# Kernel tuning notes

Hardware: AMD Instinct MI355X
Metric: run time of the kernel (lower is better)

## Reference

```python
import jax
import jax.numpy as jnp
from jax import lax
import numpy as np

D_MODEL = 1024
BATCH = 16
SEQ = 256
DEPTH = 4
DEC_BATCH = 4
DEC_SEQ = 1024

GRID_W = 64
N_EVEN = (DEPTH + 1) // 2
N_ODD = DEPTH // 2
N_MOD = 6
D_FF = 4 * D_MODEL
EPS = 1e-6

SSD_HEADS = 16
SSD_HEADDIM = 64
D_SSD = SSD_HEADS * SSD_HEADDIM
SSD_GROUPS = 4
D_STATE = 128
SSD_CONV_CH = D_SSD + 2 * SSD_GROUPS * D_STATE
IN_SSD = D_SSD + SSD_CONV_CH + 2 * SSD_HEADS
SSD_CHUNK = 64

RWKV_HEADS = 16
RWKV_HEAD = 64
D_RWKV = RWKV_HEADS * RWKV_HEAD
DECAY_LORA = 64
AAA_LORA = 64
GATE_LORA = 128
IN_RWKV = 3 * D_RWKV + 2 * DECAY_LORA + 2 * AAA_LORA + GATE_LORA
RWKV_LN_EPS = 64e-5

GLA_HEADS = 4
GLA_DK = 128
GLA_DV = 256
GLA_GATE_RANK = 16
GLA_TAU = 16.0
GLA_CHUNK = 16
IN_GLA = 2 * GLA_HEADS * GLA_DK + 2 * GLA_HEADS * GLA_DV + 2 * GLA_GATE_RANK

ML_HEADS = 4
ML_DK = 128
ML_DV = 256
ML_CHUNK = 64
IN_ML = 2 * ML_HEADS * ML_DK + 2 * ML_HEADS * ML_DV + 4 * ML_HEADS

IN_AB = IN_SSD + IN_RWKV
IN_CD = IN_GLA + IN_ML
D_MIX_AB = D_SSD + D_RWKV
D_MIX_CD = GLA_HEADS * GLA_DV + ML_HEADS * ML_DV


def rmsnorm(x, g):
    xf = x.astype(jnp.float32)
    y = xf * lax.rsqrt(jnp.mean(xf * xf, axis=-1, keepdims=True) + EPS)
    return y.astype(x.dtype) * g


def head_rmsnorm(x, g, n_heads):
    shp = x.shape
    y = rmsnorm(x.reshape(shp[:-1] + (n_heads, shp[-1] // n_heads)), g.reshape(n_heads, -1))
    return y.reshape(shp)


def head_layernorm(x, w, b, n_heads):
    shp = x.shape
    xf = x.reshape(shp[:-1] + (n_heads, shp[-1] // n_heads)).astype(jnp.float32)
    mu = jnp.mean(xf, axis=-1, keepdims=True)
    var = jnp.mean(jnp.square(xf - mu), axis=-1, keepdims=True)
    y = ((xf - mu) * lax.rsqrt(var + RWKV_LN_EPS)).reshape(shp).astype(x.dtype)
    return y * w + b


def short_conv(x, w, b, grid_rows):
    bsz, t, ch = x.shape
    w = w.astype(x.dtype)
    if grid_rows is None:
        y = lax.conv_general_dilated(x, w[1][:, None, :], (1,), 'SAME',
                                     dimension_numbers=('NWC', 'WIO', 'NWC'), feature_group_count=ch)
    else:
        y = lax.conv_general_dilated(x.reshape(bsz, grid_rows, GRID_W, ch), w[:, :, None, :], (1, 1), 'SAME',
                                     dimension_numbers=('NHWC', 'HWIO', 'NHWC'), feature_group_count=ch)
        y = y.reshape(bsz, t, ch)
    return y + b


def token_shift(x):
    xp = jnp.pad(x, ((0, 0), (1, 1), (0, 0)))
    return 0.5 * (xp[:, :-2] + xp[:, 2:])


def chunked_linear_scan(q, k, v, log_a, s0, chunk):
    out_dtype = v.dtype
    f32 = jnp.float32
    bsz, nh, t, _ = q.shape
    dv = v.shape[-1]
    nc = t // chunk
    q, k, v, la = (u.astype(f32).reshape(bsz, nh, nc, chunk, -1) for u in (q, k, v, log_a))
    b = jnp.cumsum(la, axis=3)
    b_last = b[:, :, :, -1:]
    causal = jnp.tril(jnp.ones((chunk, chunk), dtype=bool))
    if la.shape[-1] == 1:
        b0 = b[..., 0]
        seg = b0[..., :, None] - b0[..., None, :]
        dec = jnp.where(causal, jnp.exp(jnp.where(causal, seg, 0.0)), 0.0)
        scores = jnp.einsum('bhntk,bhnsk->bhnts', q, k) * dec
    else:
        cm = causal[:, :, None]
        seg = b[:, :, :, :, None, :] - b[:, :, :, None, :, :]
        dec = jnp.where(cm, jnp.exp(jnp.where(cm, seg, 0.0)), 0.0)
        scores = jnp.einsum('bhntk,bhnsk,bhntsk->bhnts', q, k, dec)
    o_intra = jnp.einsum('bhnts,bhnsv->bhntv', scores, v)
    ds = jnp.einsum('bhnsk,bhnsv->bhnkv', k * jnp.exp(b_last - b), v)
    g = jnp.exp(b_last[:, :, :, 0])

    def step(s, inp):
        g_c, ds_c = inp
        return g_c[..., None] * s + ds_c, s

    s_fin, s_start = lax.scan(step, s0.astype(f32), (jnp.moveaxis(g, 2, 0), jnp.moveaxis(ds, 2, 0)))
    s_start = jnp.moveaxis(s_start, 0, 2)
    o_inter = jnp.einsum('bhntk,bhnkv->bhntv', q * jnp.exp(b), s_start)
    o = (o_intra + o_inter).reshape(bsz, nh, t, dv)
    return o.astype(out_dtype), s_fin.astype(out_dtype)


def chunked_mlstm(q, k, v, i_pre, log_f, c0, n0, m0, chunk):
    out_dtype = v.dtype
    f32 = jnp.float32
    bsz, nh, t, _ = q.shape
    dv = v.shape[-1]
    nc = t // chunk
    q, k, v = (u.astype(f32).reshape(bsz, nh, nc, chunk, -1) for u in (q, k, v))
    ig, lf = (u.astype(f32).reshape(bsz, nh, nc, chunk) for u in (i_pre, log_f))
    b = jnp.cumsum(lf, axis=-1)
    causal = jnp.tril(jnp.ones((chunk, chunk), dtype=bool))
    dmat = jnp.where(causal, b[..., :, None] - b[..., None, :] + ig[..., None, :], -jnp.inf)
    lw_tail = b[..., -1:] - b + ig
    m_loc = jnp.max(lw_tail, axis=-1)
    w_tail = jnp.exp(lw_tail - m_loc[..., None])
    dc = jnp.einsum('bhns,bhnsk,bhnsv->bhnkv', w_tail, k, v)
    dn = jnp.einsum('bhns,bhnsk->bhnk', w_tail, k)
    g = b[..., -1]

    def step(carry, inp):
        c_s, n_s, m_s = carry
        g_c, ml_c, dc_c, dn_c = inp
        m_new = jnp.maximum(g_c + m_s, ml_c)
        a_old = jnp.exp(g_c + m_s - m_new)
        a_new = jnp.exp(ml_c - m_new)
        c_n = a_old[..., None, None] * c_s + a_new[..., None, None] * dc_c
        n_n = a_old[..., None] * n_s + a_new[..., None] * dn_c
        return (c_n, n_n, m_new), (c_s, n_s, m_s)

    xs = tuple(jnp.moveaxis(u, 2, 0) for u in (g, m_loc, dc, dn))
    (c_f, n_f, m_f), (c_st, n_st, m_st) = lax.scan(step, (c0.astype(f32), n0.astype(f32), m0.astype(f32)), xs)
    c_st, n_st, m_st = (jnp.moveaxis(u, 0, 2) for u in (c_st, n_st, m_st))
    m_inter = b + m_st[..., None]
    m_t = jnp.maximum(m_inter, jnp.max(dmat, axis=-1))
    w_inter = jnp.exp(m_inter - m_t)
    s_qk = jnp.einsum('bhntk,bhnsk->bhnts', q, k) * jnp.exp(dmat - m_t[..., None])
    num = jnp.einsum('bhnts,bhnsv->bhntv', s_qk, v) + w_inter[..., None] * jnp.einsum('bhntk,bhnkv->bhntv', q, c_st)
    den = jnp.sum(s_qk, axis=-1) + w_inter * jnp.einsum('bhntk,bhnk->bhnt', q, n_st)
    h = num / jnp.maximum(jnp.abs(den), jnp.exp(-m_t))[..., None]
    return h.reshape(bsz, nh, t, dv).astype(out_dtype), (c_f.astype(out_dtype), n_f.astype(out_dtype), m_f.astype(out_dtype))


def rwkv7_scan(r, log_w, k, v, kk, a, s0):
    out_dtype = v.dtype
    xs = tuple(jnp.moveaxis(u.astype(jnp.float32), 1, 0) for u in (r, log_w, k, v, kk, a))

    def step(s, inp):
        r_t, lw_t, k_t, v_t, kk_t, a_t = inp
        s_kk = jnp.einsum('bhvk,bhk->bhv', s, kk_t)
        s = (s * jnp.exp(lw_t)[:, :, None, :] - s_kk[..., None] * (kk_t * a_t)[:, :, None, :]
             + v_t[..., None] * k_t[:, :, None, :])
        return s, jnp.einsum('bhvk,bhk->bhv', s, r_t)

    s_fin, ys = lax.scan(step, s0.astype(jnp.float32), xs)
    return jnp.moveaxis(ys, 0, 1).astype(out_dtype), s_fin.astype(out_dtype)


def mixer_ab(h, s_ssd, s_rwkv, grid_rows, p):
    bsz, t, _ = h.shape
    proj = h @ p['w_in']
    ssd_in, rw_in = proj[..., :IN_SSD], proj[..., IN_SSD:]

    z = ssd_in[..., :D_SSD]
    xbc = jax.nn.silu(short_conv(ssd_in[..., D_SSD:D_SSD + SSD_CONV_CH], p['ssd_conv_w'], p['ssd_conv_b'], grid_rows))
    dt_raw = ssd_in[..., D_SSD + SSD_CONV_CH:].reshape(bsz, t, 2, SSD_HEADS)
    xs = xbc[..., :D_SSD].reshape(bsz, t, SSD_HEADS, SSD_HEADDIM)
    bc = xbc[..., D_SSD:].reshape(bsz, t, 2, SSD_GROUPS, D_STATE)
    rep = SSD_HEADS // SSD_GROUPS
    b_h = jnp.repeat(bc[:, :, 0], rep, axis=2)
    c_h = jnp.repeat(bc[:, :, 1], rep, axis=2)
    dt = jax.nn.softplus(dt_raw.astype(jnp.float32) + p['ssd_dt_bias'])
    log_a = dt * -jnp.exp(p['ssd_a_log'].astype(jnp.float32))
    q = c_h.transpose(0, 2, 1, 3)
    v = xs.transpose(0, 2, 1, 3)
    ys, ss = [], []
    for d in range(2):
        k = (b_h * dt[:, :, d, :, None]).transpose(0, 2, 1, 3)
        la = log_a[:, :, d].transpose(0, 2, 1)[..., None]
        args = (q, k, v, la) if d == 0 else tuple(jnp.flip(u, 2) for u in (q, k, v, la))
        y, s = chunked_linear_scan(*args, s_ssd[:, d], SSD_CHUNK)
        ys.append(y if d == 0 else jnp.flip(y, 2))
        ss.append(s)
    y_ssd = (ys[0] + ys[1]).transpose(0, 2, 1, 3) + xs * p['ssd_d'][:, None]
    y_ssd = rmsnorm(y_ssd.reshape(bsz, t, D_SSD) * jax.nn.silu(z), p['ssd_norm'])

    rw = rw_in + p['rwkv_mu'] * (token_shift(rw_in) - rw_in)
    o4 = 3 * D_RWKV + 2 * DECAY_LORA
    o5 = o4 + 2 * AAA_LORA
    r, k, v, wd, ad, gd = jnp.split(rw, [D_RWKV, 2 * D_RWKV, 3 * D_RWKV, o4, o5], axis=-1)
    wd = wd.reshape(bsz, t, 2, DECAY_LORA)
    ad = ad.reshape(bsz, t, 2, AAA_LORA)
    w_pre = (p['rwkv_w0'] + jnp.einsum('btdr,drc->btdc', jnp.tanh(wd), p['rwkv_w2'])).astype(jnp.float32)
# ... rest of the reference not shown
```

## Files before the change

kernel.hip:

```cpp
#include <hip/hip_runtime.h>
#include <hip/hip_cooperative_groups.h>
#include <cstdio>
#include <cstdint>
namespace cg = cooperative_groups;

#define LAS __attribute__((address_space(3)))
typedef unsigned short bf16_t;
typedef short bf16x8 __attribute__((ext_vector_type(8)));
typedef float f32x4 __attribute__((ext_vector_type(4)));
typedef float f32x2 __attribute__((ext_vector_type(2)));
typedef unsigned u32x4 __attribute__((ext_vector_type(4)));
typedef unsigned u32x2 __attribute__((ext_vector_type(2)));

constexpr int MTOK = 8192, DM = 1024, DFF = 4096;
constexpr int N_AB = 6560, N_AB_P = 6656, N_CD = 6192, N_CD_P = 6400;
constexpr int PROJ_LD_AB = N_AB_P, PROJ_LD_CD = N_CD_P;
constexpr int PREP_LD = 7168, LOUT_LD = 5120, LORA_K = 384, YLD = 2048;
constexpr int IN_SSD = 3104, IN_GLA = 3104;
constexpr size_t MiB = 1u << 20;
constexpr size_t WS_MOD = 0, WS_CTL = 512 * 1024, CTL_BYTES = 32768, WS_DT = 1 * MiB, WS_DA = 3 * MiB, WS_WIN = 5 * MiB, WS_WOUT = 19 * MiB, WS_WUP = 23 * MiB, WS_WDN = 31 * MiB,
                 WS_WLORA = 39 * MiB, WS_H = 41 * MiB, WS_PROJ = 57 * MiB, WS_PREP = 161 * MiB, WS_MIX = 273 * MiB, WS_MP = 305 * MiB,
                 WS_LORAA = 369 * MiB, WS_END = 375 * MiB;
constexpr size_t O_X = 0, O_SSD = 8388608, O_RWKV = 16777216, O_GLA = 20971520, O_MC = 29360128, O_MN = 37748736, O_MM = 37781504;

// ... 565 lines not shown
                *(LAS f32x4*)(LA + (16 * t4 + fr) * 128 + 16 * w + 4 * fq) = la; }
        } else if (tid < 64) {
            float ig = 0.f, la = rla;
            if (MODE == 2) { ig = rig + P.in[I_MIB][(j * 2 + dir) * 4 + h]; la = logsigmoidf_(rla + P.in[I_MFB][(j * 2 + dir) * 4 + h]); }
            float x = la;
            x += __int_as_float(__builtin_amdgcn_update_dpp(0, __float_as_int(x), 0x111, 0xF, 0xF, true));
            x += __int_as_float(__builtin_amdgcn_update_dpp(0, __float_as_int(x), 0x112, 0xF, 0xF, true));
            x += __int_as_float(__builtin_amdgcn_update_dpp(0, __float_as_int(x), 0x114, 0xF, 0xF, true));
            x += __int_as_float(__builtin_amdgcn_update_dpp(0, __float_as_int(x), 0x118, 0xF, 0xF, true));
            { const float t0 = __int_as_float(__builtin_amdgcn_readlane(__float_as_int(x), 15)), t1 = __int_as_float(__builtin_amdgcn_readlane(__float_as_int(x), 31)), t2 = __int_as_float(__builtin_amdgcn_readlane(__float_as_int(x), 47));
              const int rw = lane >> 4; x += (rw > 0 ? t0 : 0.f) + (rw > 1 ? t1 : 0.f) + (rw > 2 ? t2 : 0.f); }
            const float bl = __int_as_float(__builtin_amdgcn_readlane(__float_as_int(x), 63));
            const float kgn = MODE == 2 ? 0.08838834764831845f * __expf(ig) : 1.f;
            BV[tid] = x; IG[tid] = kgn; FV[tid] = kgn * __expf(bl - x); DTV[tid] = MODE == 0 ? rdt : 1.f;
            if (MODE == 2) { float ml = bl - x + ig;
                ml = fmaxf(ml, __int_as_float(__builtin_amdgcn_update_dpp(__float_as_int(ml), __float_as_int(ml), 0xB1, 0xF, 0xF, false)));
                ml = fmaxf(ml, __int_as_float(__builtin_amdgcn_update_dpp(__float_as_int(ml), __float_as_int(ml), 0x4E, 0xF, 0xF, false)));
                ml = fmaxf(ml, __int_as_float(__builtin_amdgcn_update_dpp(__float_as_int(ml), __float_as_int(ml), 0x141, 0xF, 0xF, false)));
                ml = fmaxf(ml, __int_as_float(__builtin_amdgcn_update_dpp(__float_as_int(ml), __float_as_int(ml), 0x140, 0xF, 0xF, false)));
                const float m01 = fmaxf(__int_as_float(__builtin_amdgcn_readlane(__float_as_int(ml), 0)), __int_as_float(__builtin_amdgcn_readlane(__float_as_int(ml), 16)));
                const float m23 = fmaxf(__int_as_float(__builtin_amdgcn_readlane(__float_as_int(ml), 32)), __int_as_float(__builtin_amdgcn_readlane(__float_as_int(ml), 48)));
                if (tid == 0) MS[0] = fmaxf(bl + MS[0], fmaxf(m01, m23)); }
        }
        __syncthreads();
        if (MODE == 1) {
            const int k = tid & 127, qd = tid >> 7; float run = 0.f;
#pragma unroll
            for (int jj = 0; jj < 16; ++jj) { run += LA[(16 * qd + jj) * 128 + k]; LA[(16 * qd + jj) * 128 + k] = run; }
            TOT[qd * 128 + k] = run;
            __syncthreads();
            if (tid < 128) TOT[4 * 128 + tid] = __expf(TOT[tid] + TOT[128 + tid] + TOT[256 + tid] + TOT[384 + tid]);
        }
        {
            float q[16], k[16]; unpack8(rq0, q); unpack8(rq1, q + 8); unpack8(rk0, k); unpack8(rk1, k + 8);
            float qs[16], ks[16];
            if (MODE == 1) { const int qd = si >> 4;
#pragma unroll
                for (int e4 = 0; e4 < 4; ++e4) { const int kk = 16 * kq + 4 * e4; const f32x4 bb = *(LAS f32x4*)(LA + si * 128 + kk), t0 = *(LAS f32x4*)(TOT + kk), t1 = *(LAS f32x4*)(TOT + 128 + kk), t2 = *(LAS f32x4*)(TOT + 256 + kk);
#pragma unroll
                    for (int e = 0; e < 4; ++e) { const float b = bb[e] + (qd > 0 ? t0[e] : 0.f) + (qd > 1 ? t1[e] : 0.f) + (qd > 2 ? t2[e] : 0.f);
                        qs[4 * e4 + e] = q[4 * e4 + e] * 0.08838834764831845f * __expf(b); ks[4 * e4 + e] = k[4 * e4 + e] * __expf(fminf(-b, 80.f)); } }
            } else { const float kgn = IG[si];
#pragma unroll
                for (int e = 0; e < 16; ++e) { qs[e] = q[e]; ks[e] = k[e] * kgn; } }
            *(LAS u32x4*)(Qs + si * CS_QLD + 16 * kq) = pack8(qs); *(LAS u32x4*)(Qs + si * CS_QLD + 16 * kq + 8) = pack8(qs + 8);
            *(LAS u32x4*)(Ks + si * CS_QLD + 16 * kq) = pack8(ks); *(LAS u32x4*)(Ks + si * CS_QLD + 16 * kq + 8) = pack8(ks + 8);
        }
        if (MODE == 1)
        {
            float kt[16];
            if (MODE == 1) { float off = 0.f; const float t0 = TOT[kx], t1 = TOT[128 + kx], t2 = TOT[256 + kx], t3 = TOT[384 + kx];
                off = (tgk > 0 ? t0 : 0.f) + (tgk > 1 ? t1 : 0.f) + (tgk > 2 ? t2 : 0.f); const float bl = (t0 + t1) + (t2 + t3);
#pragma unroll
                for (int jj = 0; jj < 16; ++jj) kt[jj] = bf2f(rkt[jj]) * __expf(bl - (LA[(16 * tgk + jj) * 128 + kx] + off));
            } else {
#pragma unroll
                for (int jj = 0; jj < 16; ++jj) kt[jj] = bf2f(rkt[jj]) * FV[16 * tgk + jj]; }
            *(LAS u32x4*)(Kt + kx * CS_SLD + 16 * tgk) = pack8(kt); *(LAS u32x4*)(Kt + kx * CS_SLD + 16 * tgk + 8) = pack8(kt + 8);
            float vt8[NVTOK];
#pragma unroll
            for (int jj = 0; jj < NVTOK; ++jj) vt8[jj] = bf2f(rvt[jj]) * (MODE == 0 ? DTV[NVTOK * tgv + jj] : 1.f);
            *(LAS u32x4*)(Vt + vx * CS_SLD + NVTOK * tgv) = pack8(vt8);
            if (NVTOK == 16) *(LAS u32x4*)(Vt + vx * CS_SLD + NVTOK * tgv + 8) = pack8(vt8 + 8);
        }
        __syncthreads();
        if (MODE != 1)
        {
            float kt[16];
            if (MODE == 1) { float off = 0.f; const float t0 = TOT[kx], t1 = TOT[128 + kx], t2 = TOT[256 + kx], t3 = TOT[384 + kx];
                off = (tgk > 0 ? t0 : 0.f) + (tgk > 1 ? t1 : 0.f) + (tgk > 2 ? t2 : 0.f); const float bl = (t0 + t1) + (t2 + t3);
#pragma unroll
                for (int jj = 0; jj < 16; ++jj) kt[jj] = bf2f(rkt[jj]) * __expf(bl - (LA[(16 * tgk + jj) * 128 + kx] + off));
            } else {
#pragma unroll
                for (int jj = 0; jj < 16; ++jj) kt[jj] = bf2f(rkt[jj]) * FV[16 * tgk + jj]; }
            *(LAS u32x4*)(Kt + kx * CS_SLD + 16 * tgk) = pack8(kt); *(LAS u32x4*)(Kt + kx * CS_SLD + 16 * tgk + 8) = pack8(kt + 8);
            float vt8[NVTOK];
#pragma unroll
            for (int jj = 0; jj < NVTOK; ++jj) vt8[jj] = bf2f(rvt[jj]) * (MODE == 0 ? DTV[NVTOK * tgv + jj] : 1.f);
            *(LAS u32x4*)(Vt + vx * CS_SLD + NVTOK * tgv) = pack8(vt8);
            if (NVTOK == 16) *(LAS u32x4*)(Vt + vx * CS_SLD + NVTOK * tgv + 8) = pack8(vt8 + 8);
        }
        if (c + 1 < nch) load_raw(c + 1);
        const int tt = w >> 1;
#pragma unroll
        for (int sj = 0; sj < 2; ++sj) { const int st = 2 * (w & 1) + sj; u32x2 wv; wv.x = 0u; wv.y = 0u;
            if (st <= tt) { f32x4 acc = (f32x4){0.f, 0.f, 0.f, 0.f};
#pragma unroll
                for (int kk = 0; kk < 4; ++kk) acc = __builtin_amdgcn_mfma_f32_16x16x32_bf16(lds_frag(Ks + (16 * st + fr) * CS_QLD + 32 * kk + 8 * fq), lds_frag(Qs + (16 * tt + fr) * CS_QLD + 32 * kk + 8 * fq), acc, 0, 0, 0);
                const int tg = 16 * tt + fr, sg = 16 * st + 4 * fq;
                if (MODE != 1) { const float bt = BV[tg]; const f32x4 bs = *(LAS f32x4*)(BV + sg);
#pragma unroll
                    for (int e = 0; e < 4; ++e) acc[e] *= __expf(fminf(bt - bs[e], 0.f)); }
#pragma unroll
                for (int e = 0; e < 4; ++e) acc[e] = (sg + e <= tg) ? acc[e] : 0.f;
                wv.x = pk2(acc[0], acc[1]); wv.y = pk2(acc[2], acc[3]); }
            *(LAS u32x2*)(Ps + (16 * tt + fr) * CS_SLD + 16 * st + 4 * fq) = wv; }
        __syncthreads();
        {
            const int tg = 16 * tt + fr; const int stp = c * 64 + tg; const int m = base + (dir ? (T - 1 - stp) : stp);
            const float ebt = MODE == 1 ? 1.f : __expf(BV[tg]);
            bf16x8 pf[2], qf[4];
#pragma unroll
            for (int ks2 = 0; ks2 < 2; ++ks2) pf[ks2] = lds_frag(Ps + tg * CS_SLD + 32 * ks2 + 8 * fq);
#pragma unroll
            for (int kk = 0; kk < 4; ++kk) qf[kk] = lds_frag(Qs + tg * CS_QLD + 32 * kk + 8 * fq);
            float rden = 1.f;
            if (MODE == 2) { f32x4 ai = (f32x4){0.f, 0.f, 0.f, 0.f}, ao = (f32x4){0.f, 0.f, 0.f, 0.f};
#pragma unroll
                for (int ks2 = 0; ks2 < 2; ++ks2) ai = __builtin_amdgcn_mfma_f32_16x16x32_bf16(lds_frag(Vt + (NV + fr) * CS_SLD + 32 * ks2 + 8 * fq), pf[ks2], ai, 0, 0, 0);
#pragma unroll
                for (int kk = 0; kk < 4; ++kk) ao = __builtin_amdgcn_mfma_f32_16x16x32_bf16(lds_frag(St + (NV + fr) * CS_QLD + 32 * kk + 8 * fq), qf[kk], ao, 0, 0, 0);
                const float den = __shfl(ai[0] + ao[0] * ebt, fr); rden = 1.f / fmaxf(fabsf(den), 1.f); }
#pragma unroll
            for (int vj = 0; vj < NVC / 2; ++vj) { const int vt = (NVC / 2) * (w & 1) + vj; f32x4 ai = (f32x4){0.f, 0.f, 0.f, 0.f}, ao = (f32x4){0.f, 0.f, 0.f, 0.f};
#pragma unroll
                for (int ks2 = 0; ks2 < 2; ++ks2) ai = __builtin_amdgcn_mfma_f32_16x16x32_bf16(lds_frag(Vt + (16 * vt + fr) * CS_SLD + 32 * ks2 + 8 * fq), pf[ks2], ai, 0, 0, 0);
#pragma unroll
                for (int kk = 0; kk < 4; ++kk) ao = __builtin_amdgcn_mfma_f32_16x16x32_bf16(lds_frag(St + (16 * vt + fr) * CS_QLD + 32 * kk + 8 * fq), qf[kk], ao, 0, 0, 0);
                u32x2 wv; wv.x = pk2((ai[0] + ao[0] * ebt) * rden, (ai[1] + ao[1] * ebt) * rden); wv.y = pk2((ai[2] + ao[2] * ebt) * rden, (ai[3] + ao[3] * ebt) * rden);
                *(u32x2*)(Y + (size_t)m * YLD + ycol0 + 16 * vt + 4 * fq) = wv; }
        }
        {
            f32x4 dec; if (MODE == 1) dec = *(LAS f32x4*)(TOT + 4 * 128 + 16 * w + 4 * fq); else { const float d = __expf(BV[63]); dec = (f32x4){d, d, d, d}; }
            bf16x8 kf[2];
#pragma unroll
            for (int ks2 = 0; ks2 < 2; ++ks2) kf[ks2] = lds_frag(Kt + (16 * w + fr) * CS_SLD + 32 * ks2 + 8 * fq);
#pragma unroll
            for (int vt = 0; vt < NVT; ++vt) { Sacc[vt] = Sacc[vt] * dec;
#pragma unroll
                for (int ks2 = 0; ks2 < 2; ++ks2) Sacc[vt] = __builtin_amdgcn_mfma_f32_16x16x32_bf16(kf[ks2], lds_frag(Vt + (16 * vt + fr) * CS_SLD + 32 * ks2 + 8 * fq), Sacc[vt], 0, 0, 0); }
        }
        __syncthreads();
#pragma unroll
        for (int vt = 0; vt < NVT; ++vt) { u32x2 wv; wv.x = pk2(Sacc[vt][0], Sacc[vt][1]); wv.y = pk2(Sacc[vt][2], Sacc[vt][3]); *(LAS u32x2*)(St + (16 * vt + fr) * CS_QLD + 16 * w + 4 * fq) = wv; }
    }
    if (s < 16) {
        float* o; int kstride; float sc = 1.f;
        if (MODE == 0) { o = P.out + O_SSD + ((size_t)((s * 2 + j) * 2 + dir) * 16 + h) * 8192; kstride = 64; }
        else { o = P.out + (MODE == 1 ? O_GLA : O_MC) + ((size_t)((s * 2 + j) * 2 + dir) * 4 + h) * 32768 + vs * NV; kstride = 256; }
        if (MODE == 2) { __syncthreads(); sc = __expf(-MS[0]); }
#pragma unroll
        for (int vt = 0; vt < NVC; ++vt)
#pragma unroll
            for (int e = 0; e < 4; ++e) o[(size_t)(16 * w + 4 * fq + e) * kstride + 16 * vt + fr] = Sacc[vt][e] * sc;
        if (MODE == 2 && vs == 0) {
            if (fr == 0) {
#pragma unroll
                for (int e = 0; e < 4; ++e) P.out[O_MN + ((size_t)((s * 2 + j) * 2 + dir) * 4 + h) * 128 + 16 * w + 4 * fq + e] = Sacc[NVT - 1][e] * sc; }
            if (tid == 0) P.out[O_MM + ((s * 2 + j) * 2 + dir) * 4 + h] = MS[0]; }
    }
}

struct RwOps { f32x4 kk0, kk1, w0, w1, kd0, kd1, ka0, ka1, r0, r1; f32x2 vv; };
__device__ __forceinline__ RwOps rw_ops(const LAS float* B, int tt, int kg, int vg) {
    const LAS float* p = B + tt * 64 + 4 * kg; RwOps o;
    o.kk0 = *(const LAS f32x4*)(p + 4096); o.kk1 = *(const LAS f32x4*)(p + 4096 + 32); o.w0 = *(const LAS f32x4*)(p + 1024); o.w1 = *(const LAS f32x4*)(p + 1024 + 32);
    o.kd0 = *(const LAS f32x4*)(p + 2048); o.kd1 = *(const LAS f32x4*)(p + 2048 + 32); o.ka0 = *(const LAS f32x4*)(p + 5120); o.ka1 = *(const LAS f32x4*)(p + 5120 + 32);
    o.r0 = *(const LAS f32x4*)(p); o.r1 = *(const LAS f32x4*)(p + 32); o.vv = *(const LAS f32x2*)(B + 3072 + tt * 64 + 2 * vg); return o;
}
__device__ __forceinline__ void rwkv_pair(const Params& P, const Ctx& C, int j, int bq, bool lng) {
    const int niter = lng ? 64 : 32; const bool act = !lng || C.tid < 256;
    const int tid = C.tid, half = tid >> 8, tl = tid & 255, kg = tl & 7, vg = tl >> 3;
    const bf16_t* PREP = (const bf16_t*)(P.ws + WS_PREP); const bf16_t* LOUT = (const bf16_t*)(P.ws + WS_PROJ);
    constexpr int BUFSZ = 6 * 1024;
    LAS float* L0 = (LAS float*)C.lds + half * 2 * BUFSZ;
    const int stt = tl >> 4, sc4 = (tl & 15) * 4;
    auto unit_of = [&](int cc, int& s, int& dir, int& h, int& lc) {
        if (lng) { s = 16 + (bq >> 5); dir = (bq >> 4) & 1; h = bq & 15; lc = cc; }
        else { const int q = 4 * bq + 2 * half + (cc >> 4); s = q >> 5; dir = (q >> 4) & 1; h = q & 15; lc = cc & 15; } };
    f32x2 S2[8];
    auto init_state = [&](int s, int dir, int h) {
        const float* s0 = s >= 16 ? P.in[I_SRWKV] + (((size_t)(((s - 16) * 2 + j) * 2 + dir) * 16 + h) * 64 + 2 * vg) * 64 : nullptr;
#pragma unroll
        for (int hh = 0; hh < 2; ++hh) { const f32x4 u0 = s0 ? *(const f32x4*)(s0 + 32 * hh + 4 * kg) : (f32x4){0.f, 0.f, 0.f, 0.f}, u1 = s0 ? *(const f32x4*)(s0 + 64 + 32 * hh + 4 * kg) : (f32x4){0.f, 0.f, 0.f, 0.f};
#pragma unroll
            for (int e = 0; e < 4; ++e) S2[hh * 4 + e] = (f32x2){u0[e], u1[e]}; } };
    u32x2 rr, rk, rv, rkk, rwl, ral; f32x4 cw0, ca0, cka;
    auto load_raw = [&](int cc) {
        int s, dir, h, lc; unit_of(cc, s, dir, h, lc);
        const int T = s < 16 ? 256 : 1024, base = s < 16 ? s * 256 : 4096 + (s - 16) * 1024;
        const int step = lc * 16 + stt; const int m = base + (dir ? (T - 1 - step) : step);
        const bf16_t* pp = PREP + (size_t)m * PREP_LD + h * 64 + sc4; const bf16_t* lo = LOUT + (size_t)m * LOUT_LD + dir * 1024 + h * 64 + sc4;
        rr = *(const u32x2*)(pp + 3072); rk = *(const u32x2*)(pp + 4096); rv = *(const u32x2*)(pp + 5120); rkk = *(const u32x2*)(pp + 6144);
        rwl = *(const u32x2*)lo; ral = *(const u32x2*)(lo + 2048);
        cw0 = *(const f32x4*)(P.in[I_W0] + (j * 2 + dir) * 1024 + h * 64 + sc4); ca0 = *(const f32x4*)(P.in[I_A0] + (j * 2 + dir) * 1024 + h * 64 + sc4); cka = *(const f32x4*)(P.in[I_KA] + j * 1024 + h * 64 + sc4);
    };
    auto write_lds = [&](LAS float* B) {
        const f32x4 r = unpack4(rr), k = unpack4(rk), v = unpack4(rv), kk = unpack4(rkk), wl = unpack4(rwl), al = unpack4(ral);
        f32x4 w, kd, kka;
#pragma unroll
        for (int e = 0; e < 4; ++e) { const float wp = cw0[e] + wl[e]; const float lw = -__expf(-softplusf_(-wp) - 0.5f); w[e] = __expf(lw);
            const float a = sigmoidf_(ca0[e] + al[e]); kd[e] = k[e] * (1.f + (a - 1.f) * cka[e]); kka[e] = kk[e] * a; }
        LAS float* p = B + stt * 64 + sc4;
        *(LAS f32x4*)(p) = r; *(LAS f32x4*)(p + 1024) = w; *(LAS f32x4*)(p + 2048) = kd; *(LAS f32x4*)(p + 3072) = v; *(LAS f32x4*)(p + 4096) = kk; *(LAS f32x4*)(p + 5120) = kka;
    };
    __syncthreads();
    if (act) { load_raw(0); write_lds(L0);
    { int s, dir, h, lc; unit_of(0, s, dir, h, lc); init_state(s, dir, h); } }
    __syncthreads();
#pragma unroll 1
    for (int cc = 0; cc < niter; ++cc) {
        if (act) {
        LAS float* B = L0 + (cc & 1) * BUFSZ;
        int s, dir, h, lc; unit_of(cc, s, dir, h, lc);
        const int T = s < 16 ? 256 : 1024, base = s < 16 ? s * 256 : 4096 + (s - 16) * 1024;
        if (cc + 1 < niter) load_raw(cc + 1);
        bf16_t* Y = (bf16_t*)(P.ws + WS_MP) + (size_t)dir * MTOK * YLD + 1024 + h * 64 + 2 * vg;
        RwOps cur = rw_ops(B, 0, kg, vg);
#pragma unroll 2
        for (int tt = 0; tt < 16; ++tt) {
            const RwOps nx = rw_ops(B, (tt + 1) & 15, kg, vg);
            const int step = lc * 16 + tt; const int m = base + (dir ? (T - 1 - step) : step);
            f32x2 da = (f32x2){0.f, 0.f}, db = (f32x2){0.f, 0.f};
#pragma unroll
            for (int e = 0; e < 4; ++e) { da = da + S2[e] * (f32x2){cur.kk0[e], cur.kk0[e]}; db = db + S2[4 + e] * (f32x2){cur.kk1[e], cur.kk1[e]}; }
            const f32x2 d2 = da + db;
            f32x2 sk2; sk2.x = row_sum8(d2.x); sk2.y = row_sum8(d2.y);
            f32x2 ya = (f32x2){0.f, 0.f}, yb = (f32x2){0.f, 0.f};
#pragma unroll
            for (int e = 0; e < 4; ++e) {
                S2[e] = S2[e] * (f32x2){cur.w0[e], cur.w0[e]} - sk2 * (f32x2){cur.ka0[e], cur.ka0[e]} + cur.vv * (f32x2){cur.kd0[e], cur.kd0[e]};
                S2[4 + e] = S2[4 + e] * (f32x2){cur.w1[e], cur.w1[e]} - sk2 * (f32x2){cur.ka1[e], cur.ka1[e]} + cur.vv * (f32x2){cur.kd1[e], cur.kd1[e]};
                ya = ya + S2[e] * (f32x2){cur.r0[e], cur.r0[e]}; yb = yb + S2[4 + e] * (f32x2){cur.r1[e], cur.r1[e]}; }
            const f32x2 y2 = ya + yb;
            const float y0 = row_sum8(y2.x), y1 = row_sum8(y2.y);
            if (kg == 0) *(unsigned*)(Y + (size_t)m * YLD) = pg8::cvt_pk_bf16(y0, y1);
            cur = nx;
        }
        const int nchU = lng ? 64 : 16;
        if (lc == nchU - 1 && s < 16) { float* o = P.out + O_RWKV + (((size_t)((s * 2 + j) * 2 + dir) * 16 + h) * 64 + 2 * vg) * 64;
#pragma unroll
            for (int hh = 0; hh < 2; ++hh) { *(f32x4*)(o + 32 * hh + 4 * kg) = (f32x4){S2[hh * 4].x, S2[hh * 4 + 1].x, S2[hh * 4 + 2].x, S2[hh * 4 + 3].x};
                *(f32x4*)(o + 64 + 32 * hh + 4 * kg) = (f32x4){S2[hh * 4].y, S2[hh * 4 + 1].y, S2[hh * 4 + 2].y, S2[hh * 4 + 3].y}; } }
        if (cc + 1 < niter) { write_lds(L0 + ((cc + 1) & 1) * BUFSZ);
            if (lc == nchU - 1) { int s2, d2_, h2, lc2; unit_of(cc + 1, s2, d2_, h2, lc2); init_state(s2, d2_, h2); } }
        }
        __syncthreads();
    }
}

__device__ __forceinline__ void scan_unit(const Params& P, const Ctx& C, int l, int type, int q) {
    const int j = l >> 1; const bool ev = (l & 1) == 0;
    if (ev) { int s, idx; if (q < 128) { s = 16 + (q >> 5); idx = q & 31; } else { const int r = q - 128; s = r >> 5; idx = r & 31; }
        chunk_scan<0>(P, C, j, s, idx >> 4, idx & 15, 0); }
    else { int s, idx; if (q < 64) { s = 16 + (q >> 4); idx = q & 15; } else { const int r = q - 64; s = r >> 4; idx = r & 15; }
        const int dir = idx >> 3, h = (idx >> 1) & 3, vs = idx & 1; if (type == 0) chunk_scan<1>(P, C, j, s, dir, h, vs); else chunk_scan<2>(P, C, j, s, dir, h, vs); }
}
__device__ __forceinline__ int queue_next(const Params& P, const Ctx& C, int l) {
    volatile LAS unsigned* qw = (volatile LAS unsigned*)(C.lds + LDS_BYTES - 16);
    __syncthreads();
    if (C.tid == 0) qw[3] = __hip_atomic_fetch_add((unsigned*)(P.ws + WS_CTL) + 6144 + 64 * l, 1u, __ATOMIC_RELAXED, __HIP_MEMORY_SCOPE_AGENT);
    __syncthreads();
    return __builtin_amdgcn_readfirstlane((int)qw[3]);
}
__device__ __forceinline__ void phase_scan(const Params& P, const Ctx& C0, int l) {
    const int G = C0.G, bid = C0.bid; const bool ev = (l & 1) == 0;
    if (ev) {
        if (G == 256) rwkv_pair(P, fresh_ctx(C0.lds), l >> 1, bid < 128 ? bid : bid - 128, bid < 128);
        else {
#pragma unroll 1
            for (int x = bid; x < 256; x += G) rwkv_pair(P, fresh_ctx(C0.lds), l >> 1, x < 128 ? x : x - 128, x < 128);
        }
#pragma unroll 1
        for (;;) { const Ctx C = fresh_ctx(C0.lds); const int x = queue_next(P, C, l); if (x >= 640) break; scan_unit(P, C, l, 0, x); }
        return;
    }
#pragma unroll 1
    for (;;) { const Ctx C = fresh_ctx(C0.lds); const int x = queue_next(P, C, l); if (x >= 640) break;
        int type, q; if (x < 128) { type = x >> 6; q = x & 63; } else { const int r = x - 128; type = r & 1; q = 64 + (r >> 1); }
        scan_unit(P, C, l, type, q); }
}

__device__ __forceinline__ void ld16(const bf16_t* p, float* o) { unpack8(*(const u32x4*)p, o); unpack8(*(const u32x4*)(p + 8), o + 8); }
__device__ __forceinline__ void ld16f(const float* p, float* o) {
#pragma unroll
    for (int q = 0; q < 4; ++q) { const f32x4 v = *(const f32x4*)(p + 4 * q); o[4 * q] = v.x; o[4 * q + 1] = v.y; o[4 * q + 2] = v.z; o[4 * q + 3] = v.w; } }
__device__ __forceinline__ void st16(bf16_t* p, const float* o) { *(u32x4*)p = pack8(o); *(u32x4*)(p + 8) = pack8(o + 8); }
struct R16 { u32x4 a, b; };
__device__ __forceinline__ R16 ldraw(const bf16_t* p) { R16 r; r.a = *(const u32x4*)p; r.b = *(const u32x4*)(p + 8); return r; }
__device__ __forceinline__ void cvt16(const R16& r, float* o) { unpack8(r.a, o); unpack8(r.b, o + 8); }
__device__ __forceinline__ void phase_post(const Params& P, const Ctx& C, int l) {
    const int j = l >> 1; const bool ev = (l & 1) == 0;
    const bf16_t* PROJ = (const bf16_t*)(P.ws + WS_PROJ); const bf16_t* PREP = (const bf16_t*)(P.ws + WS_PREP);
    const bf16_t* Y0 = (const bf16_t*)(P.ws + WS_MP); const bf16_t* Y1 = Y0 + (size_t)MTOK * YLD; bf16_t* MIX = (bf16_t*)(P.ws + WS_MIX);
    const int gw = C.bid * 8 + C.wave, NGW = C.G * 8, lane = C.lane, c0 = lane * 16;
#pragma unroll 1
    for (int m = gw; m < MTOK; m += NGW) {
        float ya[16], yb[16], t0[16], t1[16], o[16];
        if (ev) {
            const bf16_t* pp = PREP + (size_t)m * PREP_LD;
            const R16 rY0a = ldraw(Y0 + (size_t)m * YLD + c0), rY1a = ldraw(Y1 + (size_t)m * YLD + c0), rXS = ldraw(pp + c0), rSZ = ldraw(pp + 2048 + c0);
            const R16 rY0b = ldraw(Y0 + (size_t)m * YLD + 1024 + c0), rY1b = ldraw(Y1 + (size_t)m * YLD + 1024 + c0);
            const R16 rR = ldraw(pp + 3072 + c0), rK = ldraw(pp + 4096 + c0), rV = ldraw(pp + 5120 + c0), rG = ldraw(PROJ + (size_t)m * LOUT_LD + 4096 + c0);
            float pn[16], pw[16], pb[16], pk[16];
            ld16f(P.in[I_SSDN] + j * 1024 + c0, pn); ld16f(P.in[I_LNW] + j * 1024 + c0, pw); ld16f(P.in[I_LNB] + j * 1024 + c0, pb); ld16f(P.in[I_RK] + j * 1024 + c0, pk);
            cvt16(rY0a, ya); cvt16(rY1a, yb); cvt16(rXS, t0); cvt16(rSZ, t1);
            const float dsk = P.in[I_SSDD][j * 16 + (lane >> 2)]; float ss = 0.f;
#pragma unroll
            for (int e = 0; e < 16; ++e) { o[e] = (ya[e] + yb[e] + t0[e] * dsk) * t1[e]; ss += o[e] * o[e]; }
            const float rs = rsqrtf(wave_sum(ss) * (1.f / 1024.f) + 1e-6f);
#pragma unroll
            for (int e = 0; e < 16; ++e) o[e] = o[e] * rs * pn[e];
            st16(MIX + (size_t)m * 2048 + c0, o);
            cvt16(rY0b, ya); cvt16(rY1b, yb);
            float mu = 0.f;
#pragma unroll
            for (int e = 0; e < 16; ++e) { ya[e] += yb[e]; mu += ya[e]; }
            mu += __shfl_xor(mu, 1); mu += __shfl_xor(mu, 2); mu *= (1.f / 64.f);
            float var = 0.f;
#pragma unroll
            for (int e = 0; e < 16; ++e) { ya[e] -= mu; var += ya[e] * ya[e]; }
            var += __shfl_xor(var, 1); var += __shfl_xor(var, 2); var *= (1.f / 64.f);
            const float rstd = rsqrtf(var + 64e-5f);
#pragma unroll
            for (int e = 0; e < 16; ++e) o[e] = ya[e] * rstd * pw[e] + pb[e];
            cvt16(rR, ya); cvt16(rK, yb);
            float bs = 0.f;
#pragma unroll
            for (int e = 0; e < 16; ++e) bs += ya[e] * yb[e] * pk[e];
            bs += __shfl_xor(bs, 1); bs += __shfl_xor(bs, 2);
            cvt16(rV, ya); cvt16(rG, yb);
#pragma unroll
            for (int e = 0; e < 16; ++e) o[e] = (o[e] + bs * ya[e]) * yb[e];
            st16(MIX + (size_t)m * 2048 + 1024 + c0, o);
        } else {
            const bf16_t* pr = PROJ + (size_t)m * PROJ_LD_CD;
            const R16 rA0 = ldraw(Y0 + (size_t)m * YLD + c0), rB0 = ldraw(Y1 + (size_t)m * YLD + c0), rA1 = ldraw(Y0 + (size_t)m * YLD + 1024 + c0), rB1 = ldraw(Y1 + (size_t)m * YLD + 1024 + c0);
            const R16 rG0 = ldraw(pr + 2048 + c0), rG1 = ldraw(pr + IN_GLA + 2048 + c0);
            float pg[16], pm[16]; ld16f(P.in[I_GLAN] + j * 1024 + c0, pg); ld16f(P.in[I_MLN] + j * 1024 + c0, pm);
#pragma unroll
            for (int g = 0; g < 2; ++g) {
                cvt16(g == 0 ? rA0 : rA1, ya); cvt16(g == 0 ? rB0 : rB1, yb);
                float ss = 0.f;
#pragma unroll
                for (int e = 0; e < 16; ++e) { ya[e] += yb[e]; ss += ya[e] * ya[e]; }
                ss += __shfl_xor(ss, 1); ss += __shfl_xor(ss, 2); ss += __shfl_xor(ss, 4); ss += __shfl_xor(ss, 8);
                const float rs = rsqrtf(ss * (1.f / 256.f) + 1e-6f);
                cvt16(g == 0 ? rG0 : rG1, t1);
#pragma unroll
                for (int e = 0; e < 16; ++e) o[e] = ya[e] * rs * (g == 0 ? pg[e] : pm[e]) * (g == 0 ? siluf_(t1[e]) : sigmoidf_(t1[e]));
                st16(MIX + (size_t)m * 2048 + g * 1024 + c0, o);
            }
        }
    }
}

__global__ void __launch_bounds__(512, 2) hybrid_fwd(Params P) {
    extern __shared__ __attribute__((aligned(16))) unsigned char lds_raw[];
    cg::grid_group grid = cg::this_grid();
    Ctx C; C.lds = (LAS unsigned char*)lds_raw; C.tid = threadIdx.x; C.lane = C.tid & 63; C.wave = __builtin_amdgcn_readfirstlane(C.tid >> 6); C.G = gridDim.x; C.bid = blockIdx.x;
    const float* MOD = (const float*)(P.ws + WS_MOD);
    const bf16_t* H = (const bf16_t*)(P.ws + WS_H);
    if (C.tid < 4) ((volatile LAS unsigned*)(C.lds + LDS_BYTES - 16))[C.tid] = 0u;
    __syncthreads();
    const XcdBarrier xb = xcd_barrier_post((unsigned*)(P.ws + WS_CTL), (volatile LAS unsigned*)(C.lds + LDS_BYTES - 16));
    REP(1) if (PH & 1) phase_mod(P, fresh_ctx(C.lds));
    REP(2) if (PH & 2) phase_convert(P, fresh_ctx(C.lds), 0);
    if (P.ws == nullptr) grid.sync(); else GSYNC();
    if (PH & 4) phase_rows(P, fresh_ctx(C.lds), 0, nullptr, nullptr, true, P.in[I_NORMG] + 0, MOD + 0);
    GSYNC();
#pragma unroll 1
    for (int l = 0; l < 4; ++l) {
        const bool ev = (l & 1) == 0; const float* modl = MOD + (size_t)l * 5 * 6144; const float* ng = P.in[I_NORMG] + l * 4 * 1024;
        REP(8) if (PH & 8) { pg8::Gemm g{H, (const bf16_t*)(P.ws + WS_WIN), 1024, 1024, 1024}; pg8::Sched<0> S; S.init(MTOK, ev ? N_AB_P : N_CD_P, 1, 1024, C.G, C.bid);
          pg8::EpiBf16<0> E{(bf16_t*)(P.ws + WS_PROJ), ev ? PROJ_LD_AB : PROJ_LD_CD, 0}; pg8::gemm_phase(C.lds, g, S, E); }
        GSYNC();
        REP(16) if (PH & 16) { if (ev) phase_prep_even(P, fresh_ctx(C.lds), l >> 1); else phase_prep_odd(P, fresh_ctx(C.lds), l >> 1); }
        GSYNC();
        if (ev && (PH & 32)) {
            REP(32) {
            pg8::Gemm g{(const bf16_t*)(P.ws + WS_LORAA), (const bf16_t*)(P.ws + WS_WLORA), LORA_K, 128, 128}; pg8::Sched<1> S; S.init(MTOK, LOUT_LD, 1, 128, C.G, C.bid);
            pg8::EpiBf16<0> E{(bf16_t*)(P.ws + WS_PROJ), LOUT_LD, 0}; pg8::gemm_phase(C.lds, g, S, E); }
            GSYNC();
        }
        for (int rep_ = 0; rep_ < (((DUP & 64) && ev) || ((DUP & 0x4000) && !ev) ? 2 : 1); ++rep_) if (PH & 64) phase_scan(P, fresh_ctx(C.lds), l);
        GSYNC();
        REP(128) if (PH & 128) phase_post(P, fresh_ctx(C.lds), l);
        GSYNC();
        REP(256) if (PH & 256) { pg8::Gemm g{(const bf16_t*)(P.ws + WS_MIX), (const bf16_t*)(P.ws + WS_WOUT), 2048, 2048, 1024}; pg8::Sched<0> S; S.init(MTOK, 1024, 2, 1024, C.G, C.bid);
          pg8::EpiBf16<0> E{(bf16_t*)(P.ws + WS_MP), 1024, (size_t)MTOK * 1024}; pg8::gemm_phase(C.lds, g, S, E); }
        GSYNC();
        if (DUP & 512) phase_rows(P, fresh_ctx(C.lds), 1, ng + 1024, modl + 2048, true, ng + 2048, modl + 3072, true);
        if (PH & 512) phase_rows(P, fresh_ctx(C.lds), 1, ng + 1024, modl + 2048, true, ng + 2048, modl + 3072);
        GSYNC();
        REP(1024) if (PH & 1024) { pg8::Gemm g{H, (const bf16_t*)(P.ws + WS_WUP), 1024, 1024, 1024}; pg8::Sched<0> S; S.init(MTOK, 4096, 1, 1024, C.G, C.bid);
          pg8::EpiBf16<2> E{(bf16_t*)(P.ws + WS_PROJ), 4096, 0}; pg8::gemm_phase(C.lds, g, S, E); }
        GSYNC();
// ... 32 lines not shown
```

Measured before the change: 2.921 ms.

## Use idle half-block as RWKV loader and repack state along key axis

```diff
diff --git a/kernel.hip b/kernel.hip
--- a/kernel.hip
+++ b/kernel.hip
@@ -741,6 +741,8 @@
     }
 }
 
+#define LO2(q_) ((f32x2){(q_)[0], (q_)[1]})
+#define HI2(q_) ((f32x2){(q_)[2], (q_)[3]})
 struct RwOps { f32x4 kk0, kk1, w0, w1, kd0, kd1, ka0, ka1, r0, r1; f32x2 vv; };
 __device__ __forceinline__ RwOps rw_ops(const LAS float* B, int tt, int kg, int vg) {
     const LAS float* p = B + tt * 64 + 4 * kg; RwOps o;
@@ -753,18 +755,17 @@
     const int tid = C.tid, half = tid >> 8, tl = tid & 255, kg = tl & 7, vg = tl >> 3;
     const bf16_t* PREP = (const bf16_t*)(P.ws + WS_PREP); const bf16_t* LOUT = (const bf16_t*)(P.ws + WS_PROJ);
     constexpr int BUFSZ = 6 * 1024;
-    LAS float* L0 = (LAS float*)C.lds + half * 2 * BUFSZ;
+    LAS float* L0 = (LAS float*)C.lds + (lng ? 0 : half * 2 * BUFSZ);
     const int stt = tl >> 4, sc4 = (tl & 15) * 4;
     auto unit_of = [&](int cc, int& s, int& dir, int& h, int& lc) {
         if (lng) { s = 16 + (bq >> 5); dir = (bq >> 4) & 1; h = bq & 15; lc = cc; }
         else { const int q = 4 * bq + 2 * half + (cc >> 4); s = q >> 5; dir = (q >> 4) & 1; h = q & 15; lc = cc & 15; } };
-    f32x2 S2[8];
+    f32x2 Sa[4], Sb[4];
     auto init_state = [&](int s, int dir, int h) {
         const float* s0 = s >= 16 ? P.in[I_SRWKV] + (((size_t)(((s - 16) * 2 + j) * 2 + dir) * 16 + h) * 64 + 2 * vg) * 64 : nullptr;
 #pragma unroll
         for (int hh = 0; hh < 2; ++hh) { const f32x4 u0 = s0 ? *(const f32x4*)(s0 + 32 * hh + 4 * kg) : (f32x4){0.f, 0.f, 0.f, 0.f}, u1 = s0 ? *(const f32x4*)(s0 + 64 + 32 * hh + 4 * kg) : (f32x4){0.f, 0.f, 0.f, 0.f};
-#pragma unroll
-            for (int e = 0; e < 4; ++e) S2[hh * 4 + e] = (f32x2){u0[e], u1[e]}; } };
+            Sa[2 * hh] = LO2(u0); Sa[2 * hh + 1] = HI2(u0); Sb[2 * hh] = LO2(u1); Sb[2 * hh + 1] = HI2(u1); } };
     u32x2 rr, rk, rv, rkk, rwl, ral; f32x4 cw0, ca0, cka;
     auto load_raw = [&](int cc) {
         int s, dir, h, lc; unit_of(cc, s, dir, h, lc);
@@ -785,44 +786,43 @@
         *(LAS f32x4*)(p) = r; *(LAS f32x4*)(p + 1024) = w; *(LAS f32x4*)(p + 2048) = kd; *(LAS f32x4*)(p + 3072) = v; *(LAS f32x4*)(p + 4096) = kk; *(LAS f32x4*)(p + 5120) = kka;
     };
     __syncthreads();
-    if (act) { load_raw(0); write_lds(L0);
-    { int s, dir, h, lc; unit_of(0, s, dir, h, lc); init_state(s, dir, h); } }
+    if (!lng || half == 1) { load_raw(0); write_lds(L0); }
+    if (act) { int s, dir, h, lc; unit_of(0, s, dir, h, lc); init_state(s, dir, h); }
     __syncthreads();
 #pragma unroll 1
     for (int cc = 0; cc < niter; ++cc) {
+        if (lng && half == 1) { if (cc + 1 < niter) { load_raw(cc + 1); write_lds(L0 + ((cc + 1) & 1) * BUFSZ); } }
         if (act) {
         LAS float* B = L0 + (cc & 1) * BUFSZ;
         int s, dir, h, lc; unit_of(cc, s, dir, h, lc);
         const int T = s < 16 ? 256 : 1024, base = s < 16 ? s * 256 : 4096 + (s - 16) * 1024;
-        if (cc + 1 < niter) load_raw(cc + 1);
+        if (!lng && cc + 1 < niter) load_raw(cc + 1);
         bf16_t* Y = (bf16_t*)(P.ws + WS_MP) + (size_t)dir * MTOK * YLD + 1024 + h * 64 + 2 * vg;
         RwOps cur = rw_ops(B, 0, kg, vg);
 #pragma unroll 2
         for (int tt = 0; tt < 16; ++tt) {
             const RwOps nx = rw_ops(B, (tt + 1) & 15, kg, vg);
             const int step = lc * 16 + tt; const int m = base + (dir ? (T - 1 - step) : step);
-            f32x2 da = (f32x2){0.f, 0.f}, db = (f32x2){0.f, 0.f};
-#pragma unroll
-            for (int e = 0; e < 4; ++e) { da = da + S2[e] * (f32x2){cur.kk0[e], cur.kk0[e]}; db = db + S2[4 + e] * (f32x2){cur.kk1[e], cur.kk1[e]}; }
-            const f32x2 d2 = da + db;
-            f32x2 sk2; sk2.x = row_sum8(d2.x); sk2.y = row_sum8(d2.y);
-            f32x2 ya = (f32x2){0.f, 0.f}, yb = (f32x2){0.f, 0.f};
-#pragma unroll
-            for (int e = 0; e < 4; ++e) {
-                S2[e] = S2[e] * (f32x2){cur.w0[e], cur.w0[e]} - sk2 * (f32x2){cur.ka0[e], cur.ka0[e]} + cur.vv * (f32x2){cur.kd0[e], cur.kd0[e]};
-                S2[4 + e] = S2[4 + e] * (f32x2){cur.w1[e], cur.w1[e]} - sk2 * (f32x2){cur.ka1[e], cur.ka1[e]} + cur.vv * (f32x2){cur.kd1[e], cur.kd1[e]};
-                ya = ya + S2[e] * (f32x2){cur.r0[e], cur.r0[e]}; yb = yb + S2[4 + e] * (f32x2){cur.r1[e], cur.r1[e]}; }
-            const f32x2 y2 = ya + yb;
-            const float y0 = row_sum8(y2.x), y1 = row_sum8(y2.y);
+            const f32x2 da = (Sa[0] * LO2(cur.kk0) + Sa[1] * HI2(cur.kk0)) + (Sa[2] * LO2(cur.kk1) + Sa[3] * HI2(cur.kk1));
+            const f32x2 db = (Sb[0] * LO2(cur.kk0) + Sb[1] * HI2(cur.kk0)) + (Sb[2] * LO2(cur.kk1) + Sb[3] * HI2(cur.kk1));
+            const float ska = row_sum8(da.x + da.y), skb = row_sum8(db.x + db.y);
+            const f32x2 na = (f32x2){-ska, -ska}, nb = (f32x2){-skb, -skb}, va = (f32x2){cur.vv.x, cur.vv.x}, vb = (f32x2){cur.vv.y, cur.vv.y};
+            Sa[0] = Sa[0] * LO2(cur.w0) + na * LO2(cur.ka0) + va * LO2(cur.kd0); Sa[1] = Sa[1] * HI2(cur.w0) + na * HI2(cur.ka0) + va * HI2(cur.kd0);
+            Sa[2] = Sa[2] * LO2(cur.w1) + na * LO2(cur.ka1) + va * LO2(cur.kd1); Sa[3] = Sa[3] * HI2(cur.w1) + na * HI2(cur.ka1) + va * HI2(cur.kd1);
+            Sb[0] = Sb[0] * LO2(cur.w0) + nb * LO2(cur.ka0) + vb * LO2(cur.kd0); Sb[1] = Sb[1] * HI2(cur.w0) + nb * HI2(cur.ka0) + vb * HI2(cur.kd0);
+            Sb[2] = Sb[2] * LO2(cur.w1) + nb * LO2(cur.ka1) + vb * LO2(cur.kd1); Sb[3] = Sb[3] * HI2(cur.w1) + nb * HI2(cur.ka1) + vb * HI2(cur.kd1);
+            const f32x2 ya = (Sa[0] * LO2(cur.r0) + Sa[1] * HI2(cur.r0)) + (Sa[2] * LO2(cur.r1) + Sa[3] * HI2(cur.r1));
+            const f32x2 yb = (Sb[0] * LO2(cur.r0) + Sb[1] * HI2(cur.r0)) + (Sb[2] * LO2(cur.r1) + Sb[3] * HI2(cur.r1));
+            const float y0 = row_sum8(ya.x + ya.y), y1 = row_sum8(yb.x + yb.y);
             if (kg == 0) *(unsigned*)(Y + (size_t)m * YLD) = pg8::cvt_pk_bf16(y0, y1);
             cur = nx;
         }
         const int nchU = lng ? 64 : 16;
         if (lc == nchU - 1 && s < 16) { float* o = P.out + O_RWKV + (((size_t)((s * 2 + j) * 2 + dir) * 16 + h) * 64 + 2 * vg) * 64;
 #pragma unroll
-            for (int hh = 0; hh < 2; ++hh) { *(f32x4*)(o + 32 * hh + 4 * kg) = (f32x4){S2[hh * 4].x, S2[hh * 4 + 1].x, S2[hh * 4 + 2].x, S2[hh * 4 + 3].x};
-                *(f32x4*)(o + 64 + 32 * hh + 4 * kg) = (f32x4){S2[hh * 4].y, S2[hh * 4 + 1].y, S2[hh * 4 + 2].y, S2[hh * 4 + 3].y}; } }
-        if (cc + 1 < niter) { write_lds(L0 + ((cc + 1) & 1) * BUFSZ);
+            for (int hh = 0; hh < 2; ++hh) { *(f32x4*)(o + 32 * hh + 4 * kg) = (f32x4){Sa[2 * hh].x, Sa[2 * hh].y, Sa[2 * hh + 1].x, Sa[2 * hh + 1].y};
+                *(f32x4*)(o + 64 + 32 * hh + 4 * kg) = (f32x4){Sb[2 * hh].x, Sb[2 * hh].y, Sb[2 * hh + 1].x, Sb[2 * hh + 1].y}; } }
+        if (cc + 1 < niter) { if (!lng) write_lds(L0 + ((cc + 1) & 1) * BUFSZ);
             if (lc == nchU - 1) { int s2, d2_, h2, lc2; unit_of(cc + 1, s2, d2_, h2, lc2); init_state(s2, d2_, h2); } }
         }
         __syncthreads();
```

After: 2.859 ms. 2.1% less time.
